# Optimization experiments

Hardware: AMD Instinct MI355X
Metric: run time of the kernel (lower is better)

## Reference

```python
"""Two layers of a hybrid autoregressive decoder trunk.

Layer i uses token mixer (i mod 2): layer 0 is a causal multi-scale pooling mixer
(PoolFormer style), layer 1 is MoBA block-sparse attention with learned top-k block
choice and a T5 relative-position bias. Every mixer is followed by a dense squared-ReLU
MLP. Every sub-layer is pre-RMSNorm, adaLN-modulated (shift, scale, gate) by a
per-sequence conditioning vector c, and added to the residual stream. A final RMSNorm
is applied at the end.

Inputs:  x (BATCH, SEQ, D_MODEL) float32, c (BATCH, D_MODEL) float32, plus parameters.
Output:  (BATCH, SEQ, D_MODEL).
"""
import math
import jax, jax.numpy as jnp
from jax import lax

D_MODEL = 1024
BATCH = 4
SEQ = 8192
DEPTH = 2

N_MIXERS = 2
N_POOL_LAYERS = (DEPTH + 1) // 2
N_MOBA_LAYERS = DEPTH // 2
POOL_WINDOWS = (2, 4, 8, 16)
N_POOL_GROUPS = len(POOL_WINDOWS)
POOL_GROUP = D_MODEL // N_POOL_GROUPS
HEAD_DIM = 64
N_HEADS = D_MODEL // HEAD_DIM
MOBA_BLOCK = 256
MOBA_TOPK = 3
Q_CHUNK = 128
NUM_BUCKETS = 32
MAX_DISTANCE = 1024
D_FF = 4 * D_MODEL
EPS = 1e-6


def rmsnorm(x, g):
    xf = x.astype(jnp.float32)
    y = xf * lax.rsqrt(jnp.mean(xf * xf, axis=-1, keepdims=True) + EPS)
    return (y * g.astype(jnp.float32)).astype(x.dtype)


def modulate(h, shift, scale):
    return h * (1 + scale[:, None, :]) + shift[:, None, :]


def t5_bucket(dist):
    """Causal (unidirectional) T5 bucket of a non-negative int32 distance."""
    max_exact = NUM_BUCKETS // 2
    nf = jnp.maximum(dist, 1).astype(jnp.float32)
    large = max_exact + (jnp.log(nf / max_exact) / math.log(MAX_DISTANCE / max_exact)
                         * (NUM_BUCKETS - max_exact)).astype(jnp.int32)
    large = jnp.minimum(large, NUM_BUCKETS - 1)
    return jnp.where(dist < max_exact, dist, large)


def pool_mixer(h, w_pool, pool_scale):
    """Causal multi-scale pooling: per channel group g, trailing mean over POOL_WINDOWS[g]
    positions (count excludes positions before the sequence start) minus the token,
    then a per-group linear map and a per-channel scale."""
    B, S, D = h.shape
    hf = h.astype(jnp.float32)
    cs = jnp.concatenate([jnp.zeros((B, 1, D), jnp.float32), jnp.cumsum(hf, axis=1)], axis=1)
    t = jnp.arange(S)
    groups = []
    for g, w in enumerate(POOL_WINDOWS):
        sl = slice(g * POOL_GROUP, (g + 1) * POOL_GROUP)
        cs_g = cs[:, :, sl]
        lo = jnp.maximum(t + 1 - w, 0)
        win_sum = cs_g[:, 1:] - jnp.take(cs_g, lo, axis=1)
        cnt = jnp.minimum(t + 1, w).astype(jnp.float32)[None, :, None]
        groups.append(win_sum / cnt - hf[:, :, sl])
    pooled = jnp.stack(groups, axis=2)
    y = jnp.einsum('bsgi,gio->bsgo', pooled, w_pool.astype(jnp.float32)).reshape(B, S, D)
    return (y * pool_scale.astype(jnp.float32)).astype(h.dtype)


def moba_attention(h, w_qkv, w_o, rel_bias):
    """MoBA: per head, each query scores every fully-past key block by q . mean(k_block),
    keeps the top min(3, #past blocks) plus its own block (causal inside), and attends
    over the gathered blocks' keys/values with a T5 relative-position bias."""
    B, S, D = h.shape
    H, Dh, BL = N_HEADS, HEAD_DIM, MOBA_BLOCK
    qkv = h @ w_qkv
    q, k, v = jnp.split(qkv, 3, axis=-1)
    q = q.reshape(B, S, H, Dh).transpose(0, 2, 1, 3)
    k = k.reshape(B, S, H, Dh).transpose(0, 2, 1, 3)
    v = v.reshape(B, S, H, Dh).transpose(0, 2, 1, 3)
    nb = -(-S // BL)
    pad = nb * BL - S
    kb = jnp.pad(k, ((0, 0), (0, 0), (0, pad), (0, 0))).reshape(B, H, nb, BL, Dh)
    vb = jnp.pad(v, ((0, 0), (0, 0), (0, pad), (0, 0))).reshape(B, H, nb, BL, Dh)
    kmean = jnp.mean(kb.astype(jnp.float32), axis=3)
    top = min(MOBA_TOPK, nb - 1)
    scale = HEAD_DIM ** -0.5
    rb = rel_bias.astype(jnp.float32)
    rbT = rb.T
    bi = jnp.arange(B)[:, None, None]
    hi = jnp.arange(H)[None, :, None]
    hi4 = jnp.arange(H)[None, :, None, None]
    n_chunks = S // Q_CHUNK

    def chunk_fn(ci):
        s0 = ci * Q_CHUNK
        qf = lax.dynamic_slice_in_dim(q, s0, Q_CHUNK, axis=2).astype(jnp.float32)
        tq = s0 + jnp.arange(Q_CHUNK)
        own = s0 // BL
        k_own = lax.dynamic_index_in_dim(kb, own, axis=2, keepdims=False)
        v_own = lax.dynamic_index_in_dim(vb, own, axis=2, keepdims=False)
        dist_own = tq[:, None] - (own * BL + jnp.arange(BL))[None, :]
        bias_own = rb[t5_bucket(jnp.maximum(dist_own, 0))].transpose(2, 0, 1)[None]
        logit_own = jnp.einsum('bhqd,bhkd->bhqk', qf, k_own.astype(jnp.float32)) * scale + bias_own
        logit_own = jnp.where((dist_own >= 0)[None, None], logit_own, -jnp.inf)
        logits = []
        sel = []
        if top > 0:
            gate = jnp.einsum('bhqd,bhnd->bhqn', qf, kmean)
            past = jnp.arange(nb) < own
            gate = jnp.where(past[None, None, None], gate, -jnp.inf)
            _, idx = lax.top_k(gate, top)
            for r in range(top):
                idx_r = idx[..., r]
                k_sel = kb[bi, hi, idx_r]
                kpos = idx_r[..., None] * BL + jnp.arange(BL)
                dist = tq[None, None, :, None] - kpos
                bias_r = rbT[hi4, t5_bucket(jnp.maximum(dist, 0))]
                lg = jnp.einsum('bhqd,bhqkd->bhqk', qf, k_sel.astype(jnp.float32)) * scale + bias_r
                lg = jnp.where((idx_r < own)[..., None], lg, -jnp.inf)
                logits.append(lg)
                sel.append(idx_r)
        logits.append(logit_own)
        p = jax.nn.softmax(jnp.concatenate(logits, axis=-1), axis=-1)
        out = jnp.einsum('bhqk,bhkd->bhqd', p[..., top * BL:], v_own.astype(jnp.float32))
        for r in range(top):
            v_sel = vb[bi, hi, sel[r]]
            out = out + jnp.einsum('bhqk,bhqkd->bhqd', p[..., r * BL:(r + 1) * BL],
                                   v_sel.astype(jnp.float32))
        return out.astype(h.dtype)

    o = lax.map(chunk_fn, jnp.arange(n_chunks))
    o = o.transpose(1, 0, 3, 2, 4).reshape(B, S, D)
    return o @ w_o


def squared_relu_mlp(h, w_up, w_down):
    a = jax.nn.relu(h @ w_up)
    return (a * a) @ w_down


def setup_inputs(seed: int = 0) -> dict:
    key = jax.random.key(seed)
    ks = jax.random.split(key, 16)
    f32 = jnp.float32
    D = D_MODEL
    nrm = lambda k, shape, s: jax.random.normal(k, shape, f32) * s
    return {
        "x": nrm(ks[0], (BATCH, SEQ, D), 1.0),
        "c": nrm(ks[1], (BATCH, D), 1.0),
        "rel_bias": nrm(ks[2], (NUM_BUCKETS, N_HEADS), 0.5),
        "w_mod": nrm(ks[3], (DEPTH, D, 6 * D), 0.5 * D ** -0.5),
        "b_mod": nrm(ks[4], (DEPTH, 6 * D), 0.02),
        "norm_mix": 1.0 + nrm(ks[5], (DEPTH, D), 0.02),
        "norm_mlp": 1.0 + nrm(ks[6], (DEPTH, D), 0.02),
        "w_pool": nrm(ks[7], (N_POOL_LAYERS, N_POOL_GROUPS, POOL_GROUP, POOL_GROUP), POOL_GROUP ** -0.5),
        "pool_scale": 1.0 + nrm(ks[8], (N_POOL_LAYERS, D), 0.05),
        "w_qkv": nrm(ks[9], (N_MOBA_LAYERS, D, 3 * D), D ** -0.5),
        "w_o": nrm(ks[10], (N_MOBA_LAYERS, D, D), D ** -0.5),
        "w_up": nrm(ks[11], (DEPTH, D, D_FF), D ** -0.5),
        "w_down": nrm(ks[12], (DEPTH, D_FF, D), D_FF ** -0.5),
        "norm_final": 1.0 + nrm(ks[13], (D,), 0.02),
    }


def reference(x, c, rel_bias, w_mod, b_mod, norm_mix, norm_mlp, w_pool, pool_scale,
              w_qkv, w_o, w_up, w_down, norm_final):
    c_act = jax.nn.silu(c)
    for i in range(DEPTH):
        mod = c_act @ w_mod[i] + b_mod[i]
        sh1, sc1, g1, sh2, sc2, g2 = jnp.split(mod, 6, axis=-1)
        h = modulate(rmsnorm(x, norm_mix[i]), sh1, sc1)
        if i % N_MIXERS == 0:
            y = pool_mixer(h, w_pool[i // N_MIXERS], pool_scale[i // N_MIXERS])
        else:
            y = moba_attention(h, w_qkv[i // N_MIXERS], w_o[i // N_MIXERS], rel_bias)
        x = x + g1[:, None, :] * y
        h = modulate(rmsnorm(x, norm_mlp[i]), sh2, sc2)
        x = x + g2[:, None, :] * squared_relu_mlp(h, w_up[i], w_down[i])
    return rmsnorm(x, norm_final)
```

## Files before the change

kernel.hip:

```cpp
#include <hip/hip_runtime.h>
#include <cstdio>
#include <cstdint>

__device__ __forceinline__ float shx(float v, int m, int lane) { return __builtin_bit_cast(float, __builtin_amdgcn_ds_bpermute((lane ^ m) << 2, __builtin_bit_cast(int, v))); }
__device__ __forceinline__ unsigned shup(unsigned v, int o, int lane) { return (unsigned)__builtin_amdgcn_ds_bpermute(((lane - o) & 63) << 2, (int)v); }
__device__ __forceinline__ size_t hm_off(size_t row, int b, int h) { return (row + (size_t)(15 * b + h) * 8192) * 64; }
__device__ __forceinline__ int lane_id() { unsigned z = 0u; asm volatile("" : "+s"(z)); return (int)__builtin_amdgcn_mbcnt_hi(~0u, __builtin_amdgcn_mbcnt_lo(~0u, z)); }

namespace pg8 {
#define PG8_LAS __attribute__((address_space(3)))
#define PG8_GAS __attribute__((address_space(1)))
typedef unsigned short bf16_t;
typedef short bf16x8 __attribute__((ext_vector_type(8)));
typedef float f32x4 __attribute__((ext_vector_type(4)));
typedef unsigned u32x4 __attribute__((ext_vector_type(4)));
constexpr int BM = 256, BK = 64, HALF = 128, HTB = HALF * BK * 2, STAGE_BYTES = 8 * HTB, NXCD = 8, WGM = 8;

__host__ __device__ __forceinline__ int lds_byte(int r, int c) { const int st = (r >> 4) * 2 + (c >> 5), rr = r & 15, cc = c & 31, ob = rr * 64 + cc * 2; return st * 1024 + (ob ^ (((ob >> 9) & 1) << 5)); }
__host__ __device__ __forceinline__ void stage_rc(int b, int& R, int& C) { const int st = b / 1024, sb = b % 1024, swz = sb ^ (((sb >> 9) & 1) << 5); R = (st >> 1) * 16 + swz / 64; C = (st & 1) * 32 + (swz % 64) / 2; }
__host__ __device__ __forceinline__ int perm32(int rho) { const int n = rho >> 4, i = rho & 15; return 8 * (i >> 2) + 4 * n + (i & 3); }

struct Unit { int pm, pn; };
struct Gemm { const PG8_GAS bf16_t* A; const PG8_GAS bf16_t* Bt; int M, N, K, lda, a_pn_off, a_tileb; };

struct StaticOrder {
    int nM, nN, nwg, G, c;
    __host__ __device__ void init(int M, int N, int G_, int c_) { nM = M / BM; nN = N / BM; nwg = nM * nN; G = G_; c = c_; }
    __host__ __device__ bool next(int i, Unit& u) const {
        const long L = (long)i * G + c; if (L >= nwg) return false;
        int wgid = (int)L; { const int q = nwg / NXCD, r = nwg % NXCD, xcd = wgid % NXCD, off = wgid / NXCD; wgid = (xcd < r ? xcd * (q + 1) : r * (q + 1) + (xcd - r) * q) + off; }
        const int nig = WGM * nN, gid = wgid / nig, fm = gid * WGM, gsz = (nM - fm) < WGM ? (nM - fm) : WGM;
        u.pm = fm + ((wgid % nig) % gsz); u.pn = (wgid % nig) / gsz; return true;
    }
};

__device__ __forceinline__ unsigned cvt_pk_bf16(float lo, float hi) { unsigned r; asm volatile("v_cvt_pk_bf16_f32 %0, %1, %2" : "=v"(r) : "v"(lo), "v"(hi)); return r; }

constexpr int SEQ_ = 8192;
constexpr float EPS_ = 1e-6f;
constexpr float C2_ = 0.125f * 1.4426950408889634f;


__device__ __forceinline__ float row_rstd(const PG8_GAS float* SS, int row, int fq, int fr) {
    const f32x4 s4 = *(const PG8_GAS f32x4*)(SS + (size_t)row * 16 + 4 * fq);
    float s = (s4[0] + s4[1]) + (s4[2] + s4[3]);
    const int ln = fq * 16 + fr; s += shx(s, 16, ln); s += shx(s, 32, ln);
    return rsqrtf(s * (1.0f / 1024.0f) + EPS_);
}

constexpr int RSTD_TAB_OFF = 132096;
__device__ __forceinline__ void fill_rstd_tab(PG8_LAS unsigned char* ldsbase, int par, const PG8_GAS float* SS, int pm, int wid, int lane) {
    if (lane < 32) { const int r = wid * 32 + lane; const PG8_GAS f32x4* p = (const PG8_GAS f32x4*)(SS + (size_t)(pm * BM + r) * 16);
        const f32x4 a = p[0], b = p[1], c = p[2], d = p[3];
        const float g0 = (a[0] + a[1]) + (a[2] + a[3]), g1 = (b[0] + b[1]) + (b[2] + b[3]), g2 = (c[0] + c[1]) + (c[2] + c[3]), g3 = (d[0] + d[1]) + (d[2] + d[3]);
        ((PG8_LAS float*)(ldsbase + RSTD_TAB_OFF + par * 1024))[r] = rsqrtf(((g0 + g1) + (g2 + g3)) * (1.0f / 1024.0f) + EPS_); }
}
__device__ __forceinline__ f32x4 bf_lo4(const u32x4& w) { return (f32x4){__builtin_bit_cast(float, w.x << 16), __builtin_bit_cast(float, w.x & 0xffff0000u), __builtin_bit_cast(float, w.y << 16), __builtin_bit_cast(float, w.y & 0xffff0000u)}; }
__device__ __forceinline__ f32x4 bf_hi4(const u32x4& w) { return (f32x4){__builtin_bit_cast(float, w.z << 16), __builtin_bit_cast(float, w.z & 0xffff0000u), __builtin_bit_cast(float, w.w << 16), __builtin_bit_cast(float, w.w & 0xffff0000u)}; }
struct EpiRes {
    static constexpr bool PERM = true, NEEDS_RSTD = false;
    const PG8_GAS bf16_t* Rb; PG8_GAS bf16_t* Xb; const PG8_GAS float* gate; const PG8_GAS float* cscale; const PG8_GAS float* gnext; const PG8_GAS float* scn; PG8_GAS bf16_t* XN; PG8_GAS float* SS;
    __device__ __forceinline__ void operator()(f32x4 (&acc)[2][2][4][2], const Unit& u, int wr, int wc, int fr, int fq) const {
        const int b = u.pm >> 5, colb = u.pn * BM + wc * 32 + 8 * fq, row0 = u.pm * BM + wr * 64 + fr;
        float ssq[2][4];
#pragma unroll
        for (int bj = 0; bj < 2; ++bj) {
            f32x4 gt[2], cs[2];
#pragma unroll
            for (int n = 0; n < 2; ++n) { const int col = colb + bj * HALF + 4 * n;
                f32x4 gv = *(const PG8_GAS f32x4*)(gate + b * 6144 + col); if (cscale) gv = gv * *(const PG8_GAS f32x4*)(cscale + col); gt[n] = gv;
                const f32x4 sc = *(const PG8_GAS f32x4*)(scn + b * 6144 + col); cs[n] = *(const PG8_GAS f32x4*)(gnext + col) * (sc + 1.0f); }
#pragma unroll
            for (int ai = 0; ai < 2; ++ai)
#pragma unroll
                for (int m = 0; m < 4; ++m) { const size_t off = ((size_t)(u.pm * 4 + u.pn) * 256 + (wr * 64 + fr + ai * HALF + m * 16)) * 256 + (wc * 32 + 8 * fq + bj * HALF);
                    const u32x4 rw = *(const PG8_GAS u32x4*)(Rb + off); const f32x4 r0 = bf_lo4(rw), r1 = bf_hi4(rw);
                    const f32x4 y0 = r0 + gt[0] * acc[ai][bj][m][0], y1 = r1 + gt[1] * acc[ai][bj][m][1];
                    u32x4 xw; xw.x = cvt_pk_bf16(y0[0], y0[1]); xw.y = cvt_pk_bf16(y0[2], y0[3]); xw.z = cvt_pk_bf16(y1[0], y1[1]); xw.w = cvt_pk_bf16(y1[2], y1[3]);
                    *(PG8_GAS u32x4*)(Xb + off) = xw;
                    const f32x4 x0 = bf_lo4(xw), x1 = bf_hi4(xw);
                    const float q = (x0[0] * x0[0] + x0[1] * x0[1]) + (x0[2] * x0[2] + x0[3] * x0[3]) + (x1[0] * x1[0] + x1[1] * x1[1]) + (x1[2] * x1[2] + x1[3] * x1[3]);
                    ssq[ai][m] = (bj == 0) ? q : ssq[ai][m] + q;
                    const f32x4 a0 = x0 * cs[0], a1 = x1 * cs[1]; u32x4 w; w.x = cvt_pk_bf16(a0[0], a0[1]); w.y = cvt_pk_bf16(a0[2], a0[3]); w.z = cvt_pk_bf16(a1[0], a1[1]); w.w = cvt_pk_bf16(a1[2], a1[3]);
// ... 470 lines not shown
                const int sA = s0 + 16 * st + 8 * rh;
                f32x4 sum = {0.f, 0.f, 0.f, 0.f};
                { const int cnt0 = (sA < w) ? sA : w; for (int i = 1; i <= cnt0; ++i) sum += *(const LAS f32x4*)(ring + ((sA - i) & 31) * 1024 + 4 * c4); }
#pragma unroll
                for (int r = 0; r < 8; ++r) { const int s = sA + r; const f32x4 cur = *(const LAS f32x4*)(ring + (s & 31) * 1024 + 4 * c4);
                    sum += cur; if (s >= w) sum -= *(const LAS f32x4*)(ring + ((s - w) & 31) * 1024 + 4 * c4);
                    const float inv = 1.0f / (float)((s + 1 < w) ? s + 1 : w);
                    const f32x4 p = (sum * inv - cur) * sc1;
                    v2u o; o.x = pk2(p[0], p[1]); o.y = pk2(p[2], p[3]);
                    *(GAS v2u*)(XN + ((size_t)b * SEQ + s) * D + 4 * c4) = o; }
            }
            __syncthreads();
        }
    }
}

__device__ __forceinline__ int t5_bucket(int dist) {
    if (dist < 16) return dist;
    int b = 16;
    b += (dist >= 21); b += (dist >= 27); b += (dist >= 35); b += (dist >= 46); b += (dist >= 59); b += (dist >= 77); b += (dist >= 99); b += (dist >= 128);
    b += (dist >= 166); b += (dist >= 216); b += (dist >= 280); b += (dist >= 363); b += (dist >= 470); b += (dist >= 609); b += (dist >= 790);
    return b;
}
namespace att {
typedef short bf16x8 __attribute__((ext_vector_type(8)));
typedef short s16x4 __attribute__((ext_vector_type(4)));
typedef short v4i16_t __attribute__((ext_vector_type(4)));
typedef float f32x16 __attribute__((ext_vector_type(16)));
typedef float f32x2_t __attribute__((ext_vector_type(2)));
typedef __bf16 bf16x2_t __attribute__((ext_vector_type(2)));
typedef LAS const char* lds_cptr;
constexpr int L_K = 0, L_V = 32768, L_LUT = 132096, L_QI = 141312, L_CUM = 142336, L_PRE = 142592;
constexpr int LUTN = 2304;
__device__ __forceinline__ int crow(int r, int hi) { return (r & 3) + 8 * (r >> 2) + 4 * hi; }
__device__ __forceinline__ unsigned cvtpk(float lo, float hi) { f32x2_t v = {lo, hi}; bf16x2_t b = __builtin_convertvector(v, bf16x2_t); return __builtin_bit_cast(unsigned, b); }
__device__ __forceinline__ s16x4 vtr(lds_cptr p) { return __builtin_bit_cast(s16x4, __builtin_amdgcn_ds_read_tr16_b64_v4i16((LAS v4i16_t*)p)); }
__device__ __forceinline__ float swap_add(float v) { auto rr = __builtin_amdgcn_permlane32_swap(__float_as_uint(v), __float_as_uint(v), false, false); return __uint_as_float(rr[0]) + __uint_as_float(rr[1]); }

__device__ __forceinline__ void load_kv(LAS unsigned char* lds, const GAS bf16* Kb, const GAS bf16* Vb, int b, int h, int n, int w, int lane) {
#pragma unroll
    for (int t = 0; t < 4; ++t) {
        const size_t kr = (size_t)b * SEQ + n * BLK + 64 * t + lane, vr = (size_t)b * SEQ + n * BLK + 64 * t + 16 * (w & 3) + (lane >> 2);
        const v4u kv = *(const GAS v4u*)(Kb + hm_off(kr, b, h) + w * 8);
        const v4u vv = *(const GAS v4u*)(Vb + hm_off(vr, b, h) + (w >> 2) * 32 + (lane & 3) * 8);
        *(LAS v4u*)(lds + L_K + t * 8192 + w * 1024 + lane * 16) = kv;
        *(LAS v4u*)(lds + L_V + t * 8192 + w * 1024 + lane * 16) = vv;
    }
}
__device__ __forceinline__ void build_lut(LAS unsigned char* lds, const GAS float* rel_bias, int h, int tid) {
    for (int i = tid; i < LUTN; i += NWAVES * 64) ((LAS float*)(lds + L_LUT))[i] = (i <= 2047) ? rel_bias[t5_bucket(2047 - i) * NH + h] * LOG2E : 0.f;
}
__device__ __forceinline__ void qk_tile(f32x16& p0, f32x16& p1, lds_cptr Kt, const bf16x8* qr, const f32x16& cinit, int r32, int hi) {
    lds_cptr kb = Kt + hi * 1024 + r32 * 16;
#pragma unroll
    for (int d0 = 0; d0 < 4; ++d0) {
        const bf16x8 b0 = *(LAS const bf16x8*)(kb + d0 * 2048), b1 = *(LAS const bf16x8*)(kb + d0 * 2048 + 512);
        if (d0 == 0) { p0 = __builtin_amdgcn_mfma_f32_32x32x16_bf16(b0, qr[0], cinit, 0, 0, 0); p1 = __builtin_amdgcn_mfma_f32_32x32x16_bf16(b1, qr[0], cinit, 0, 0, 0); }
        else { p0 = __builtin_amdgcn_mfma_f32_32x32x16_bf16(b0, qr[d0], p0, 0, 0, 0); p1 = __builtin_amdgcn_mfma_f32_32x32x16_bf16(b1, qr[d0], p1, 0, 0, 0); }
    }
}
template <bool BIAS, bool MASK>
__device__ __forceinline__ void softmax_tile(f32x16& p0, f32x16& p1, LAS const float* lutp, int jt, int qrel, int hi, float& l, v4u* pa) {
#pragma unroll
    for (int r = 0; r < 16; ++r) { const int ko = 64 * jt + (r & 3) + 8 * (r >> 2);
        if (BIAS) { p0[r] += lutp[ko]; p1[r] += lutp[ko + 32]; }
        if (MASK) { const int kv = ko + 4 * hi; if (kv > qrel) p0[r] = -INFINITY; if (kv + 32 > qrel) p1[r] = -INFINITY; }
        p0[r] = __builtin_amdgcn_exp2f(p0[r]); p1[r] = __builtin_amdgcn_exp2f(p1[r]); }
    float s = 0.f;
#pragma unroll
    for (int r = 0; r < 16; ++r) s += p0[r] + p1[r];
    l += s;
    pa[0] = (v4u){cvtpk(p0[0], p0[1]), cvtpk(p0[2], p0[3]), cvtpk(p0[4], p0[5]), cvtpk(p0[6], p0[7])};
    pa[1] = (v4u){cvtpk(p0[8], p0[9]), cvtpk(p0[10], p0[11]), cvtpk(p0[12], p0[13]), cvtpk(p0[14], p0[15])};
    pa[2] = (v4u){cvtpk(p1[0], p1[1]), cvtpk(p1[2], p1[3]), cvtpk(p1[4], p1[5]), cvtpk(p1[6], p1[7])};
    pa[3] = (v4u){cvtpk(p1[8], p1[9]), cvtpk(p1[10], p1[11]), cvtpk(p1[12], p1[13]), cvtpk(p1[14], p1[15])};
}
__device__ __forceinline__ void pv_tile(f32x16* o, lds_cptr vp, const v4u* pa) {
#pragma unroll
    for (int d0 = 0; d0 < 2; ++d0)
#pragma unroll
        for (int ks = 0; ks < 4; ++ks) { const s16x4 lo = vtr(vp + d0 * 4096 + ks * 1024), hi = vtr(vp + d0 * 4096 + ks * 1024 + 512);
            const bf16x8 vf = (bf16x8){lo[0], lo[1], lo[2], lo[3], hi[0], hi[1], hi[2], hi[3]};
            o[d0] = __builtin_amdgcn_mfma_f32_32x32x16_bf16(vf, __builtin_bit_cast(bf16x8, pa[ks]), o[d0], 0, 0, 0); }
}
__device__ __forceinline__ void load_q_raw(bf16x8* qr, const GAS bf16* Qb, size_t qrow, int b, int h, int hi) {
#pragma unroll
    for (int d0 = 0; d0 < 4; ++d0) { const v4u v = *(const GAS v4u*)(Qb + hm_off(qrow, b, h) + d0 * 16 + hi * 8); qr[d0] = __builtin_bit_cast(bf16x8, v); }
}
__device__ __forceinline__ float q_norm2(const bf16x8* qr) {
    float q2 = 0.f;
#pragma unroll
    for (int d0 = 0; d0 < 4; ++d0) { const v4u v = __builtin_bit_cast(v4u, qr[d0]);
#pragma unroll
        for (int j = 0; j < 4; ++j) { const float a = __builtin_bit_cast(float, v[j] << 16), c = __builtin_bit_cast(float, v[j] & 0xffff0000u); q2 += a * a + c * c; } }
    return swap_add(q2);
}

__device__ __forceinline__ float ref_exponent(float q2, float kmax2, float bmax) { return __builtin_sqrtf(q2 * kmax2) * 1.002f + bmax + 0.01f; }
__device__ __forceinline__ void head_bounds(const GAS float* KBM, const GAS float* rel_bias, int bh, int h, int lane, float& kmax2, float& bmax) {
    float k = KBM[bh * 32 + (lane & 31)], bb = rel_bias[(lane & 31) * NH + h] * LOG2E;
#pragma unroll
    for (int o = 1; o < 32; o <<= 1) { k = fmaxf(k, shx(k, o, lane)); bb = fmaxf(bb, shx(bb, o, lane)); }
    kmax2 = k; bmax = bb;
}
__device__ __forceinline__ void store_row(GAS bf16* rowp, const f32x16* o, float scale, int hi, bool act) {
    unsigned w0[8], w1[8];
#pragma unroll
    for (int k = 0; k < 4; ++k) { w0[2 * k] = cvtpk(o[0][4 * k] * scale, o[0][4 * k + 1] * scale); w0[2 * k + 1] = cvtpk(o[0][4 * k + 2] * scale, o[0][4 * k + 3] * scale);
        w1[2 * k] = cvtpk(o[1][4 * k] * scale, o[1][4 * k + 1] * scale); w1[2 * k + 1] = cvtpk(o[1][4 * k + 2] * scale, o[1][4 * k + 3] * scale); }
#pragma unroll
    for (int i = 0; i < 8; ++i) { auto r = __builtin_amdgcn_permlane32_swap(w0[i], w1[i], false, false); w0[i] = r[0]; w1[i] = r[1]; }
    if (act) {
#pragma unroll
        for (int k = 0; k < 4; ++k) *(GAS v4u*)(rowp + 32 * hi + 8 * k) = (v4u){w0[2 * k], w0[2 * k + 1], w1[2 * k], w1[2 * k + 1]}; }
}
__device__ __forceinline__ void add_row(f32x16* o, const GAS bf16* rowp, int hi) {
    v4u v[4];
#pragma unroll
    for (int k = 0; k < 4; ++k) v[k] = *(const GAS v4u*)(rowp + 32 * hi + 8 * k);
#pragma unroll
    for (int k = 0; k < 4; ++k) { auto r0 = __builtin_amdgcn_permlane32_swap(v[k][0], v[k][2], false, false); auto r1 = __builtin_amdgcn_permlane32_swap(v[k][1], v[k][3], false, false);
        o[0][4 * k] += __builtin_bit_cast(float, r0[0] << 16); o[0][4 * k + 1] += __builtin_bit_cast(float, r0[0] & 0xffff0000u);
        o[0][4 * k + 2] += __builtin_bit_cast(float, r1[0] << 16); o[0][4 * k + 3] += __builtin_bit_cast(float, r1[0] & 0xffff0000u);
        o[1][4 * k] += __builtin_bit_cast(float, r0[1] << 16); o[1][4 * k + 1] += __builtin_bit_cast(float, r0[1] & 0xffff0000u);
        o[1][4 * k + 2] += __builtin_bit_cast(float, r1[1] << 16); o[1][4 * k + 3] += __builtin_bit_cast(float, r1[1] & 0xffff0000u); }
}
__device__ __forceinline__ GAS bf16* po_row(GAS unsigned char* ws, GAS float* outbuf, int b, int h, int t, int slot) {
    return (b < 2 ? (GAS bf16*)outbuf : (GAS bf16*)(ws + WS_POB)) + ((((size_t)((b & 1) * 16 + h) * SEQ + t) * 3 + slot) * 64);
}

__device__ __forceinline__ void route(Frame& F) {
    GAS unsigned char* ws = F.ws;
    const GAS bf16* Qb = (const GAS bf16*)(ws + WS_Q); const GAS bf16* Kb = (const GAS bf16*)(ws + WS_K);
    const GAS float* KMP = (const GAS float*)(ws + WS_KMP);
    GAS unsigned short* SEG = (GAS unsigned short*)(ws + WS_SEG); GAS unsigned* CNT = (GAS unsigned*)(ws + WS_CNT); GAS unsigned* TOT = (GAS unsigned*)(ws + WS_CTL) + CW_TOT;
    GAS float* KBM = (GAS float*)(ws + WS_KBM);
    int tid = F.wave * 64 + lane_id(); asm volatile("" : "+v"(tid));
    const int hf = tid >> 8, t = tid & 255, lane = tid & 63, w4 = (tid >> 6) & 3;
    LAS float* kms = (LAS float*)(F.lds + hf * 16384);
    LAS unsigned* cntw = (LAS unsigned*)(F.lds + hf * 16384 + 8192);
    LAS float* kbw = (LAS float*)(F.lds + hf * 16384 + 8192 + 512);
    for (int it = 0; it < 4; ++it) {
        const int id = it * 512 + F.vcu * 2 + hf, own = id >> 6, bh = id & 63, b = bh >> 4, h = bh & 15;
        __syncthreads();
        for (int i = t; i < NBLK * 64; i += 256) { const int n = i >> 6, d = i & 63; const size_t o = ((size_t)(b * 32 + n) * 2) * 1024 + h * 64 + d; kms[i] = (KMP[o] + KMP[o + 1024]) * (1.0f / 256.0f); }
        const size_t row = (size_t)b * SEQ + own * BLK + t;
        float q[64];
        { const GAS v4u* qp = (const GAS v4u*)(Qb + hm_off(row, b, h));
#pragma unroll
          for (int i = 0; i < 8; ++i) { const v4u v = qp[i];
#pragma unroll
              for (int j = 0; j < 4; ++j) { q[8 * i + 2 * j] = __builtin_bit_cast(float, v[j] << 16); q[8 * i + 2 * j + 1] = __builtin_bit_cast(float, v[j] & 0xffff0000u); } } }
        { const GAS v4u* kp = (const GAS v4u*)(Kb + hm_off(row, b, h)); float k2 = 0.f;
#pragma unroll
          for (int i = 0; i < 8; ++i) { const v4u v = kp[i];
#pragma unroll
              for (int j = 0; j < 4; ++j) { const float a = __builtin_bit_cast(float, v[j] << 16), c = __builtin_bit_cast(float, v[j] & 0xffff0000u); k2 += a * a + c * c; } }
#pragma unroll
          for (int o = 1; o < 64; o <<= 1) k2 = fmaxf(k2, shx(k2, o, lane));
          if (lane == 0) kbw[w4] = k2; }
        __syncthreads();
        float g1 = -INFINITY, g2 = -INFINITY, g3 = -INFINITY; int i1 = -1, i2 = -1, i3 = -1;
        for (int n = 0; n < own; ++n) {
            float g = 0.f;
#pragma unroll
            for (int d4 = 0; d4 < 16; ++d4) { const f32x4 kv = *(const LAS f32x4*)(kms + n * 64 + 4 * d4); g += q[4 * d4] * kv[0] + q[4 * d4 + 1] * kv[1] + q[4 * d4 + 2] * kv[2] + q[4 * d4 + 3] * kv[3]; }
// ... 40 lines not shown
        unsigned run = inc - loc;
        for (int i = 0; i < 31; ++i) { pre[31 * lane + i] = run; const unsigned nc = (TOT[31 * lane + i] + 255u) >> 8; run += nc + (nc ? 1u : 0u); }
        if (lane == 63) pre[1984] = run; }
    __syncthreads();
    const int U = (int)pre[1984];
    int p = (int)(((long)F.vcu * U) / F.G); const int phi = (int)(((long)(F.vcu + 1) * U) / F.G);
    int e = 0; { int lo = 0, hi2 = 1984; while (hi2 - lo > 1) { const int mid = (lo + hi2) >> 1; if ((int)pre[mid] <= p) lo = mid; else hi2 = mid; } e = lo; }
    auto next_run = [&](GRun& R) -> bool {
        while (p < phi) {
            while (p >= (int)pre[e + 1]) ++e;
            const int k = p - (int)pre[e], nch = (int)pre[e + 1] - (int)pre[e] - 1;
            const int c0 = k > 0 ? k - 1 : 0; int c1 = phi - (int)pre[e] - 1; c1 = c1 < nch ? c1 : nch;
            p = (int)pre[e] + 1 + c1;
            if (c1 > c0) { R.e = e; R.c0 = c0; R.c1 = c1; return true; }
        }
        return false;
    };
    auto scan_cnt = [&](unsigned v) -> unsigned { unsigned inc = v;
#pragma unroll
        for (int o = 1; o < 32; o <<= 1) { const unsigned t2 = shup(inc, o, lane); if ((lane & 31) >= o) inc += t2; }
        return inc; };
    int cur_h = -1, cur_bh = -1, rb = 0; float kmax2 = 0.f, bmax = 0.f, rb31 = 0.f;
    GRun cur, nxt; bool hc = next_run(cur);
    unsigned cntN = 0, totN = 0, cumv = 0, tot = 0;
    if (hc) { const int bh = cur.e / 31, n = cur.e - bh * 31; dma_kv(F.lds, Kb, Vb, bh >> 4, bh & 15, n, w, lane);
        cntN = ((lane & 31) > n) ? CNT[((size_t)bh * 32 + (lane & 31)) * 32 + n] : 0u; totN = TOT[cur.e]; }
    GTile tcur, tnxt; unsigned ownB = 0, entB = 0xffffffffu; bool mine = false;
    auto fetch_ent = [&](int c, bool valid, int n, const GAS unsigned short* segb, unsigned cv, unsigned tt, unsigned& own_o) -> unsigned {
        const unsigned g0 = 256u * c + 32u * w, g = g0 + r32;
        const bool tile_ok = valid && g0 < tt;
        unsigned own = (unsigned)(n + 1), base = 0u;
        if (tile_ok) {
            int lo = n + 1, hi2 = 32;
            while (hi2 - lo > 1) { const int mid = (lo + hi2) >> 1; if (__builtin_amdgcn_readlane(cv, mid - 1) <= g0) lo = mid; else hi2 = mid; }
            own = (unsigned)lo; base = (lo == n + 1) ? 0u : __builtin_amdgcn_readlane(cv, lo - 1);
            for (int o = lo + 1; o < 32; ++o) { const unsigned s2 = __builtin_amdgcn_readlane(cv, o - 1); if (s2 > g0 + 31u) break; if (s2 <= g) { own = (unsigned)o; base = s2; } }
        }
        const bool lane_ok = tile_ok && g < tt;
        const unsigned idx = lane_ok ? (g - base) : 0u;
        const unsigned v = (unsigned)segb[(size_t)own * 32 * 256 + idx];
        own_o = own;
        return lane_ok ? v : 0xffffffffu;
    };
    auto make_tile = [&](unsigned ent, unsigned own, int b, int h, int n, GTile& T) {
        const bool act = ent != 0xffffffffu;
        const int tq = act ? (int)(own * BLK + (ent & 255u)) : SEQ - 1;
        T.info = (unsigned)tq | (act ? (((ent >> 8) & 3u) << 16) | (1u << 18) | ((own - n <= 4) ? (1u << 19) : 0u) : 0u);
        load_q_raw(T.qr, Qb, (size_t)b * SEQ + tq, b, h, hi);
    };
    auto start_run = [&](const GRun& R) {
        const int bh = R.e / 31, n = R.e - bh * 31; const GAS unsigned short* segb = SEG + ((size_t)bh * 32 * 32 + n) * 256;
        cumv = scan_cnt(cntN); tot = totN;
        mine = (unsigned)(256 * R.c0 + 32 * w) < tot;
        entB = 0xffffffffu; ownB = 0;
        if (mine) { unsigned ownA; const unsigned entA = fetch_ent(R.c0, true, n, segb, cumv, tot, ownA); make_tile(entA, ownA, bh >> 4, bh & 15, n, tcur);
            entB = fetch_ent(R.c0 + 1, R.c0 + 1 < R.c1, n, segb, cumv, tot, ownB); }
    };
    if (hc) start_run(cur);
    while (hc) {
        const bool hn = next_run(nxt);
        const int c0 = cur.c0, c1 = cur.c1, bh = cur.e / 31, n = cur.e - bh * 31, b = bh >> 4, h = bh & 15;
        const GAS unsigned short* segb = SEG + ((size_t)bh * 32 * 32 + n) * 256;
        LAS unsigned char* kv = F.lds + rb * 65536;
        __builtin_amdgcn_s_waitcnt(0x0F70);
        __syncthreads();
        if (hn) { const int bh2 = nxt.e / 31, n2 = nxt.e - bh2 * 31;
            cntN = ((lane & 31) > n2) ? CNT[((size_t)bh2 * 32 + (lane & 31)) * 32 + n2] : 0u; totN = TOT[nxt.e]; }
        if (bh != cur_bh) { head_bounds(KBM, F.rel_bias, bh, h, lane, kmax2, bmax); rb31 = F.rel_bias[31 * NH + h] * LOG2E; cur_bh = bh;
            if (h != cur_h) { build_lut(F.lds, F.rel_bias, h, tid); cur_h = h; __syncthreads(); } }
        const lds_cptr Kl = (lds_cptr)(kv + L_K), vp0 = (lds_cptr)(kv + L_V) + ((lane >> 4) & 1) * 32 + (lane & 3) * 8 + (4 * hi + ((lane & 15) >> 2)) * 64;
        if (mine) for (int c = c0; c < c1; ++c) {
            if ((unsigned)(256 * c + 32 * w) >= tot) break;
            make_tile(entB, ownB, b, h, n, tnxt);
            entB = fetch_ent(c + 2, c + 2 < c1, n, segb, cumv, tot, ownB);
            const unsigned info = tcur.info; const int tq = (int)(info & 0xffffu); const bool near = (info >> 19) & 1u;
            const float mref = ref_exponent(q_norm2(tcur.qr), kmax2, bmax);
            const bool anynear = __any(near);
            const int tqrel = near ? (tq - n * BLK) : 1755;
            LAS const float* lutp = (LAS const float*)(F.lds + L_LUT) + (2047 - tqrel + 4 * hi);
            f32x16 cinit; { const float cc = anynear ? -mref : (rb31 - mref);
#pragma unroll
                for (int r = 0; r < 16; ++r) cinit[r] = cc; }
            f32x16 o[2]; o[0] = f32x16{}; o[1] = f32x16{}; float l = 0.f;
            { f32x16 pA0, pA1, pB0, pB1; v4u pa[4];
              qk_tile(pA0, pA1, Kl, tcur.qr, cinit, r32, hi);
#pragma unroll
              for (int j = 0; j < 4; ++j) {
                if (j < 3) qk_tile(pB0, pB1, Kl + (j + 1) * 8192, tcur.qr, cinit, r32, hi);
                if (anynear) softmax_tile<true, false>(pA0, pA1, lutp, j, 0, hi, l, pa); else softmax_tile<false, false>(pA0, pA1, lutp, j, 0, hi, l, pa);
                pv_tile(o, vp0 + j * 8192, pa);
                pA0 = pB0; pA1 = pB1; } }
            l = swap_add(l);
            { const bool act = (info >> 18) & 1u; const int slot = (int)((info >> 16) & 3u);
              GAS bf16* dump = (GAS bf16*)(ws + WS_DUMP) + (size_t)F.vcu * 4096 + lane * 64;
              store_row(act ? po_row(ws, F.out, b, h, tq, slot) : dump - 32 * hi, o, 1.0f, hi, true);
              GAS float* plp = act ? PL + (((size_t)bh * SEQ + tq) * 3) + slot : (GAS float*)dump;
              *plp = l; }
            tcur = tnxt;
        }
        if (hn) { start_run(nxt);
            const int bh2 = nxt.e / 31, n2 = nxt.e - bh2 * 31; dma_kv(F.lds + (rb ^ 1) * 65536, Kb, Vb, bh2 >> 4, bh2 & 15, n2, w, lane); }
        cur = nxt; hc = hn; rb ^= 1;
    }
    asm volatile("s_waitcnt vmcnt(0)" ::: "memory");
    __syncthreads();
}

__device__ __forceinline__ void own_block(Frame& F) {
    GAS unsigned char* ws = F.ws;
    const GAS bf16* Qb = (const GAS bf16*)(ws + WS_Q); const GAS bf16* Kb = (const GAS bf16*)(ws + WS_K); const GAS bf16* Vb = (const GAS bf16*)(ws + WS_V); GAS bf16* Ob = (GAS bf16*)(ws + WS_O);
    const GAS float* KBM = (const GAS float*)(ws + WS_KBM); const GAS float* PL = (const GAS float*)(ws + WS_PL);
    int tid = F.wave * 64 + lane_id(); asm volatile("" : "+v"(tid));
    const int lane = tid & 63, w = __builtin_amdgcn_readfirstlane(tid >> 6), r32 = lane & 31, hi = lane >> 5;
    const int bh = F.vcu & 63, b = bh >> 4, h = bh & 15, own0 = F.vcu >> 6, nun = (NBLK - own0 + 3) / 4;
    __syncthreads();
    build_lut(F.lds, F.rel_bias, h, tid);
    float kmax2, bmax; head_bounds(KBM, F.rel_bias, bh, h, lane, kmax2, bmax);
    const int qrel = 32 * w + r32;
    LAS const float* lutp = (LAS const float*)(F.lds + L_LUT) + (2047 - qrel + 4 * hi);
    const int jd = w >> 1;
    bf16x8 qn[4];
    dma_kv(F.lds, Kb, Vb, b, h, own0, w, lane);
    load_q_raw(qn, Qb, (size_t)b * SEQ + own0 * BLK + qrel, b, h, hi);
    for (int i = 0; i < nun; ++i) {
        const int own = own0 + 4 * i; const size_t qrow = (size_t)b * SEQ + own * BLK + qrel;
        LAS unsigned char* kv = F.lds + (i & 1) * 65536;
        bf16x8 qr[4];
#pragma unroll
        for (int d0 = 0; d0 < 4; ++d0) qr[d0] = qn[d0];
        asm volatile("s_waitcnt vmcnt(0)" ::: "memory");
        __syncthreads();
        if (i + 1 < nun) { dma_kv(F.lds + ((i + 1) & 1) * 65536, Kb, Vb, b, h, own + 4, w, lane); load_q_raw(qn, Qb, qrow + 4 * BLK, b, h, hi); }
        const float mref = ref_exponent(q_norm2(qr), kmax2, bmax);
        f32x16 cinit;
#pragma unroll
        for (int r = 0; r < 16; ++r) cinit[r] = -mref;
        f32x16 o[2]; o[0] = f32x16{}; o[1] = f32x16{}; float l = 0.f;
        const lds_cptr Kl = (lds_cptr)(kv + L_K), vp0 = (lds_cptr)(kv + L_V) + ((lane >> 4) & 1) * 32 + (lane & 3) * 8 + (4 * hi + ((lane & 15) >> 2)) * 64;
        for (int j = 0; j <= jd; ++j) { f32x16 p0, p1; v4u pa[4];
            qk_tile(p0, p1, Kl + j * 8192, qr, cinit, r32, hi);
            if (j == jd) softmax_tile<true, true>(p0, p1, lutp, j, qrel, hi, l, pa); else softmax_tile<true, false>(p0, p1, lutp, j, qrel, hi, l, pa);
            pv_tile(o, vp0 + j * 8192, pa); }
        l = swap_add(l);
        const int nsl = own < 3 ? own : 3; const int tq = own * BLK + qrel;
        for (int sl = 0; sl < nsl; ++sl) { add_row(o, po_row(ws, F.out, b, h, tq, sl), hi); l += PL[(((size_t)bh * SEQ + tq) * 3) + sl]; }
        store_row(Ob + qrow * D + h * 64, o, 1.0f / l, hi, true);
    }
    asm volatile("s_waitcnt vmcnt(0)" ::: "memory");
    __syncthreads();
}
}

__device__ __forceinline__ void final_norm(Frame& Fr) {
    struct { int lane, vcu, wave, G; const GAS float* norm_final; GAS float* out; } F{Fr.wave * 64 + lane_id(), Fr.vcu, Fr.wave, Fr.G, Fr.norm_final, Fr.out};
    asm volatile("" : "+v"(F.lane)); F.lane &= 63;
    const int gw = F.vcu * NWAVES + F.wave, NGW = F.G * NWAVES;
    f32x4 gam[4];
#pragma unroll
    for (int j = 0; j < 4; ++j) gam[j] = *(const GAS f32x4*)(F.norm_final + 4 * (F.lane + 64 * j));
    for (int row = gw; row < M; row += NGW) { GAS float* xr = F.out + (size_t)row * D; f32x4 v[4]; float ss = 0.f;
#pragma unroll
        for (int j = 0; j < 4; ++j) { v[j] = *(const GAS f32x4*)(xr + 4 * (F.lane + 64 * j)); ss += (v[j][0] * v[j][0] + v[j][1] * v[j][1]) + (v[j][2] * v[j][2] + v[j][3] * v[j][3]); }
#pragma unroll
        for (int o = 1; o < 64; o <<= 1) ss += shx(ss, o, F.lane);
        const float rstd = rsqrtf(ss * (1.0f / D) + EPS);
#pragma unroll
        for (int j = 0; j < 4; ++j) *(GAS f32x4*)(xr + 4 * (F.lane + 64 * j)) = v[j] * rstd * gam[j]; }
}

__global__ void __launch_bounds__(NWAVES * 64, 2) fwd_megakernel(Args args) {
    __shared__ __attribute__((aligned(16))) unsigned char lds[LDS_BYTES];
    Frame F;
    F.lds = (LAS unsigned char*)lds;
    F.tid = threadIdx.x; F.lane = F.tid & 63; F.wave = __builtin_amdgcn_readfirstlane(F.tid >> 6);
// ... 74 lines not shown
```

Baseline: 1.833 ms.

## Software-pipeline MoBA attention tile with compile-time slot schedule interleaving MFMA, LDS loads, and exp

Replaces the per-64-key QK/softmax/PV loop in the attention inner tile with a fully unrolled 64-slot compile-time schedule. Each slot issues one MFMA, prefetches LDS fragments two slots ahead in a rotating buffer, and interleaves exp2/pack work for earlier half-tiles, with sched_barrier fencing. The aim is to hide LDS latency and overlap transcendental softmax work with matrix-core issue instead of running them in serialized phases. It adds register pressure and depends on the hand-chosen ordering beating the compiler's own scheduling.

```diff
diff --git a/kernel.hip b/kernel.hip
--- a/kernel.hip
+++ b/kernel.hip
@@ -1,4 +1,5 @@
 #include <hip/hip_runtime.h>
+#include <utility>
 #include <cstdio>
 #include <cstdint>
 
@@ -635,6 +636,77 @@
         for (int ks = 0; ks < 4; ++ks) { const s16x4 lo = vtr(vp + d0 * 4096 + ks * 1024), hi = vtr(vp + d0 * 4096 + ks * 1024 + 512);
             const bf16x8 vf = (bf16x8){lo[0], lo[1], lo[2], lo[3], hi[0], hi[1], hi[2], hi[3]};
             o[d0] = __builtin_amdgcn_mfma_f32_32x32x16_bf16(vf, __builtin_bit_cast(bf16x8, pa[ks]), o[d0], 0, 0, 0); }
+}
+__device__ __forceinline__ void qk_half(f32x16& p, lds_cptr Kt, int s, const bf16x8* qr, const f32x16& cinit, int r32, int hi) {
+    lds_cptr kb = Kt + hi * 1024 + r32 * 16 + s * 512;
+#pragma unroll
+    for (int d0 = 0; d0 < 4; ++d0) { const bf16x8 b0 = *(LAS const bf16x8*)(kb + d0 * 2048);
+        if (d0 == 0) p = __builtin_amdgcn_mfma_f32_32x32x16_bf16(b0, qr[0], cinit, 0, 0, 0); else p = __builtin_amdgcn_mfma_f32_32x32x16_bf16(b0, qr[d0], p, 0, 0, 0); }
+}
+template <bool BIAS>
+__device__ __forceinline__ void softmax_half(f32x16& p, LAS const float* lutp, int jt, int s, float& l, v4u& pa0, v4u& pa1) {
+#pragma unroll
+    for (int r = 0; r < 16; ++r) { const int ko = 64 * jt + 32 * s + (r & 3) + 8 * (r >> 2);
+        if (BIAS) p[r] += lutp[ko];
+        p[r] = __builtin_amdgcn_exp2f(p[r]); }
+    float sm = 0.f;
+#pragma unroll
+    for (int r = 0; r < 16; ++r) sm += p[r];
+    l += sm;
+    pa0 = (v4u){cvtpk(p[0], p[1]), cvtpk(p[2], p[3]), cvtpk(p[4], p[5]), cvtpk(p[6], p[7])};
+    pa1 = (v4u){cvtpk(p[8], p[9]), cvtpk(p[10], p[11]), cvtpk(p[12], p[13]), cvtpk(p[14], p[15])};
+}
+__device__ __forceinline__ void pv_half(f32x16* o, lds_cptr vp, int s, const v4u& pa0, const v4u& pa1) {
+#pragma unroll
+    for (int d0 = 0; d0 < 2; ++d0)
+#pragma unroll
+        for (int kk = 0; kk < 2; ++kk) { const int ks = 2 * s + kk; const s16x4 lo = vtr(vp + d0 * 4096 + ks * 1024), hi = vtr(vp + d0 * 4096 + ks * 1024 + 512);
+            const bf16x8 vf = (bf16x8){lo[0], lo[1], lo[2], lo[3], hi[0], hi[1], hi[2], hi[3]};
+            o[d0] = __builtin_amdgcn_mfma_f32_32x32x16_bf16(vf, __builtin_bit_cast(bf16x8, kk ? pa1 : pa0), o[d0], 0, 0, 0); }
+}
+struct SlotD { int kind, t, idx; };
+__device__ __forceinline__ constexpr SlotD slot_desc(int g) {
+    if (g < 4) return SlotD{0, 0, g};
+    if (g < 8) return SlotD{0, 1, g - 4};
+    if (g < 56) { const int tt = (g - 8) / 8 + 1, i = (g - 8) % 8; return (i & 1) ? SlotD{1, tt - 1, i >> 1} : SlotD{0, tt + 1, i >> 1}; }
+    if (g < 60) return SlotD{1, 6, g - 56};
+    return SlotD{1, 7, g - 60};
+}
+template <bool BIAS>
+struct TileMath {
+    f32x16 P[2]; unsigned pk[2][8]; v4u fr[3]; f32x2_t lv[4]; float e0, e1, l0, l1;
+    f32x16* o; lds_cptr kb, vp0; const bf16x8* qr; const f32x16* cinit; LAS const float* lutp;
+    template <int G> __device__ __forceinline__ v4u load_frag() { constexpr SlotD d = slot_desc(G);
+        if (d.kind == 0) return *(LAS const v4u*)(kb + (d.t >> 1) * 8192 + (d.t & 1) * 512 + d.idx * 2048);
+        constexpr int d0 = d.idx >> 1, ks = 2 * (d.t & 1) + (d.idx & 1); lds_cptr vp = vp0 + (d.t >> 1) * 8192 + d0 * 4096 + ks * 1024;
+        const s16x4 a = vtr(vp), c = vtr(vp + 512); return __builtin_bit_cast(v4u, (bf16x8){a[0], a[1], a[2], a[3], c[0], c[1], c[2], c[3]}); }
+    template <int Q> __device__ __forceinline__ f32x2_t lut_pair() { constexpr int t = Q >> 3, r0 = 2 * (Q & 7), ko = 64 * (t >> 1) + 32 * (t & 1) + (r0 & 3) + 8 * (r0 >> 2); return (f32x2_t){lutp[ko], lutp[ko + 1]}; }
+    template <int Q> __device__ __forceinline__ void chunk() { constexpr int t = Q >> 3, c = Q & 7;
+        if constexpr (Q > 0) { l0 += e0; l1 += e1; pk[((Q - 1) >> 3) & 1][(Q - 1) & 7] = cvtpk(e0, e1); }
+        float x0 = P[t & 1][2 * c], x1 = P[t & 1][2 * c + 1];
+        if constexpr (BIAS) { x0 += lv[Q & 3][0]; x1 += lv[Q & 3][1]; if constexpr (Q + 3 < 64) lv[(Q + 3) & 3] = lut_pair<Q + 3>(); }
+        e0 = __builtin_amdgcn_exp2f(x0); e1 = __builtin_amdgcn_exp2f(x1); }
+    template <int G> __device__ __forceinline__ void slot() {
+        if constexpr (G + 2 < 64) fr[(G + 2) % 3] = load_frag<G + 2>();
+        { constexpr SlotD d = slot_desc(G); const bf16x8 a = __builtin_bit_cast(bf16x8, fr[G % 3]);
+          if constexpr (d.kind == 0) { if constexpr (d.idx == 0) P[d.t & 1] = __builtin_amdgcn_mfma_f32_32x32x16_bf16(a, qr[0], *cinit, 0, 0, 0); else P[d.t & 1] = __builtin_amdgcn_mfma_f32_32x32x16_bf16(a, qr[d.idx], P[d.t & 1], 0, 0, 0); }
+          else { constexpr int d0 = d.idx >> 1, kk = d.idx & 1;
+              o[d0] = __builtin_amdgcn_mfma_f32_32x32x16_bf16(a, __builtin_bit_cast(bf16x8, (v4u){pk[d.t & 1][4 * kk], pk[d.t & 1][4 * kk + 1], pk[d.t & 1][4 * kk + 2], pk[d.t & 1][4 * kk + 3]}), o[d0], 0, 0, 0); } }
+        if constexpr (G >= 4 && G < 8) { chunk<2 * (G - 4)>(); chunk<2 * (G - 4) + 1>(); }
+        else if constexpr (G >= 8 && G < 56) chunk<G>();
+        else if constexpr (G >= 56 && G < 60) { chunk<56 + 2 * (G - 56)>(); chunk<56 + 2 * (G - 56) + 1>(); if constexpr (G == 59) { l0 += e0; l1 += e1; pk[1][7] = cvtpk(e0, e1); } }
+        __builtin_amdgcn_sched_barrier(0);
+    }
+    template <int... G> __device__ __forceinline__ void run(std::integer_sequence<int, G...>) { (slot<G>(), ...); }
+};
+template <bool BIAS>
+__device__ __forceinline__ void tile_math(f32x16* o, float& l, lds_cptr Kl, lds_cptr vp0, const bf16x8* qr, const f32x16& cinit, LAS const float* lutp, int r32, int hi) {
+    TileMath<BIAS> T; T.o = o; T.kb = Kl + hi * 1024 + r32 * 16; T.vp0 = vp0; T.qr = qr; T.cinit = &cinit; T.lutp = lutp; T.e0 = T.e1 = T.l0 = T.l1 = 0.f;
+    if constexpr (BIAS) { T.lv[0] = T.template lut_pair<0>(); T.lv[1] = T.template lut_pair<1>(); T.lv[2] = T.template lut_pair<2>(); }
+    T.fr[0] = T.template load_frag<0>(); T.fr[1] = T.template load_frag<1>();
+    __builtin_amdgcn_sched_barrier(0);
+    T.run(std::make_integer_sequence<int, 64>{});
+    l += T.l0 + T.l1;
 }
 __device__ __forceinline__ void load_q_raw(bf16x8* qr, const GAS bf16* Qb, size_t qrow, int b, int h, int hi) {
 #pragma unroll
@@ -841,14 +913,7 @@
 #pragma unroll
                 for (int r = 0; r < 16; ++r) cinit[r] = cc; }
             f32x16 o[2]; o[0] = f32x16{}; o[1] = f32x16{}; float l = 0.f;
-            { f32x16 pA0, pA1, pB0, pB1; v4u pa[4];
-              qk_tile(pA0, pA1, Kl, tcur.qr, cinit, r32, hi);
-#pragma unroll
-              for (int j = 0; j < 4; ++j) {
-                if (j < 3) qk_tile(pB0, pB1, Kl + (j + 1) * 8192, tcur.qr, cinit, r32, hi);
-                if (anynear) softmax_tile<true, false>(pA0, pA1, lutp, j, 0, hi, l, pa); else softmax_tile<false, false>(pA0, pA1, lutp, j, 0, hi, l, pa);
-                pv_tile(o, vp0 + j * 8192, pa);
-                pA0 = pB0; pA1 = pB1; } }
+            if (anynear) tile_math<true>(o, l, Kl, vp0, tcur.qr, cinit, lutp, r32, hi); else tile_math<false>(o, l, Kl, vp0, tcur.qr, cinit, lutp, r32, hi);
             l = swap_add(l);
             { const bool act = (info >> 18) & 1u; const int slot = (int)((info >> 16) & 3u);
               GAS bf16* dump = (GAS bf16*)(ws + WS_DUMP) + (size_t)F.vcu * 4096 + lane * 64;
```

Result: no change. 1.814 ms (-1.1%).
